# Kernel optimization log

Measured on AMD Instinct MI355X. Metric: run time of the kernel, lower is better.

The kernel has to match this reference:

```python
"""Two-layer hybrid decoder trunk (causal), post-norm with DeepNorm residual scaling.

Each layer:
  z = x @ W_in  (one combined input projection, columns partitioned among all head groups)
  branch A: HGRN2 gated linear recurrence with state expansion (8 heads, 128x128 state), chunkwise
  branch B: multi-scale causal pooling (4 channel groups, windows 2/4/8/16) minus token, per-group map, per-channel scale
  branch C: chunked causal spatial gating unit (gMLP), 8 head groups, 128x128 lower-triangular position mixing
  merge: sum_b sigmoid(gate_b(x)) * (branch_b @ P_b), then one output projection W_out
  x = LN(alpha*x + mix);  x = LN(alpha*x + ConvFFN(x))   (gated MLP, causal depthwise conv width 3)
Inputs: x (BATCH, SEQ, D_MODEL) float32 plus per-layer weights stacked on a leading DEPTH axis.
Output: (BATCH, SEQ, D_MODEL).
"""
import jax, jax.numpy as jnp
from jax import lax
import numpy as np

D_MODEL = 2048
BATCH = 4
SEQ = 2048
DEPTH = 2

HG_HEADS = 8
HG_KDIM = 128
HG_VDIM = 128
HG_WIDTH = HG_HEADS * HG_VDIM
HG_CHUNK = 64
POOL_WINDOWS = (2, 4, 8, 16)
POOL_GROUPS = len(POOL_WINDOWS)
POOL_WIDTH = 1024
POOL_GDIM = POOL_WIDTH // POOL_GROUPS
SG_GROUPS = 8
SG_WIDTH = 1024
SG_GDIM = SG_WIDTH // SG_GROUPS
SG_CHUNK = 128
N_BRANCH = 3
D_FF = 5632
CONV_W = 3
LN_EPS = 1e-5
RMS_EPS = 1e-6
DN_ALPHA = (2 * DEPTH) ** 0.25
DN_BETA = (8 * DEPTH) ** -0.25
IN_WIDTHS = (HG_HEADS * HG_KDIM, HG_HEADS * HG_KDIM, HG_WIDTH, HG_WIDTH,
             POOL_WIDTH, SG_WIDTH, SG_WIDTH, N_BRANCH * D_MODEL)
D_IN = sum(IN_WIDTHS)
IN_SPLITS = tuple(int(c) for c in np.cumsum(IN_WIDTHS)[:-1])


def layer_norm(x, g, b):
    xf = x.astype(jnp.float32)
    mu = jnp.mean(xf, axis=-1, keepdims=True)
    var = jnp.mean(jnp.square(xf - mu), axis=-1, keepdims=True)
    y = (xf - mu) * lax.rsqrt(var + LN_EPS) * g.astype(jnp.float32) + b.astype(jnp.float32)
    return y.astype(x.dtype)


def hgrn2_mixer(q, f_raw, v, og, lb, norm_g):
    """q, f_raw: (B,S,H*K); v, og: (B,S,H*V); lb: (H*K,) lower bound; norm_g: (H*V,)."""
    B, S, _ = v.shape
    dt = v.dtype
    nc = S // HG_CHUNK
    f32 = jnp.float32
    lbf = lb.astype(f32)
    fr = f_raw.astype(f32)
    qf = jax.nn.silu(q.astype(f32))
    log_f = jnp.logaddexp(jnp.log(lbf), jnp.log1p(-lbf) + jax.nn.log_sigmoid(fr))
    kf = (1.0 - lbf) * jax.nn.sigmoid(-fr)
    vf = v.astype(f32)

    def to_chunks(t, d):
        return t.reshape(B, nc, HG_CHUNK, HG_HEADS, d).transpose(1, 0, 3, 2, 4)

    qc, kc, lfc = to_chunks(qf, HG_KDIM), to_chunks(kf, HG_KDIM), to_chunks(log_f, HG_KDIM)
    vc = to_chunks(vf, HG_VDIM)
    causal = jnp.tril(jnp.ones((HG_CHUNK, HG_CHUNK), dtype=bool))

    def step(state, inp):
        q_c, k_c, lf_c, v_c = inp
        b = jnp.cumsum(lf_c, axis=2)
        b_last = b[:, :, -1:, :]
        o_inter = jnp.einsum('bhck,bhkv->bhcv', q_c * jnp.exp(b), state)
        diff = b[:, :, :, None, :] - b[:, :, None, :, :]
        decay = jnp.exp(jnp.where(causal[:, :, None], diff, -jnp.inf))
        scores = jnp.einsum('bhtk,bhtsk,bhsk->bhts', q_c, decay, k_c)
        o = o_inter + jnp.einsum('bhts,bhsv->bhtv', scores, v_c)
        new_state = (jnp.exp(b_last[:, :, 0, :])[..., None] * state
                     + jnp.einsum('bhsk,bhsv->bhkv', k_c * jnp.exp(b_last - b), v_c))
        return new_state, o

    s0 = jnp.zeros((B, HG_HEADS, HG_KDIM, HG_VDIM), f32)
    _, o = lax.scan(step, s0, (qc, kc, lfc, vc))
    o = o.transpose(1, 0, 3, 2, 4).reshape(B, S, HG_HEADS, HG_VDIM)
    o = o * lax.rsqrt(jnp.mean(jnp.square(o), axis=-1, keepdims=True) + RMS_EPS)
    o = o.reshape(B, S, HG_WIDTH) * norm_g.astype(f32) * jax.nn.silu(og.astype(f32))
    return o.astype(dt)


def pool_mixer(p, w_grp, scale):
    """p: (B,S,POOL_WIDTH); w_grp: (G,Cg,Cg); scale: (POOL_WIDTH,)."""
    B, S, _ = p.shape
    dt = p.dtype
    pf = p.astype(jnp.float32).reshape(B, S, POOL_GROUPS, POOL_GDIM)
    cs = jnp.cumsum(pf, axis=1)
    count_base = jnp.arange(1, S + 1, dtype=jnp.float32)
    outs = []
    for g, w in enumerate(POOL_WINDOWS):
        c = cs[:, :, g]
        lagged = jnp.pad(c, ((0, 0), (w, 0), (0, 0)))[:, :S]
        mean = (c - lagged) / jnp.minimum(count_base, float(w))[None, :, None]
        outs.append(mean - pf[:, :, g])
    pooled = jnp.stack(outs, axis=2)
    y = jnp.einsum('bsgc,gcd->bsgd', pooled, w_grp.astype(jnp.float32)).reshape(B, S, POOL_WIDTH)
    return (y * scale.astype(jnp.float32)).astype(dt)


def sgu_mixer(u, v, ln_g, ln_b, w_s, b_s):
    """u, v: (B,S,SG_WIDTH); w_s: (G,T,T) position mixing; b_s: (G,T)."""
    B, S, _ = u.shape
    u = jax.nn.gelu(u)
    v = layer_norm(jax.nn.gelu(v), ln_g, ln_b)
    nc = S // SG_CHUNK
    vc = v.reshape(B, nc, SG_CHUNK, SG_GROUPS, SG_GDIM)
    w = w_s * jnp.tril(jnp.ones((SG_CHUNK, SG_CHUNK), dtype=w_s.dtype))
    mixed = jnp.einsum('gts,bnsgd->bntgd', w, vc) + b_s.T[None, None, :, :, None]
    return u * mixed.reshape(B, S, SG_WIDTH)


def conv_ffn(x, w_up, conv_w, conv_b, w_down):
    """Gated MLP with causal depthwise conv (width CONV_W) on the up-projection."""
    h = x @ w_up
    S = h.shape[1]
    hp = jnp.pad(h, ((0, 0), (CONV_W - 1, 0), (0, 0)))
    acc = conv_b + conv_w[0] * hp[:, 0:S]
    for j in range(1, CONV_W):
        acc = acc + conv_w[j] * hp[:, j:j + S]
    a, b = jnp.split(acc, 2, axis=-1)
    return (jax.nn.silu(a) * b) @ w_down


def setup_inputs(seed: int = 0) -> dict:
    key = jax.random.key(seed)
    ks = jax.random.split(key, 24)
    L = DEPTH

    def nrm(k, shape, scale):
        return jax.random.normal(k, shape, jnp.float32) * scale

    return {
        "x": nrm(ks[0], (BATCH, SEQ, D_MODEL), 1.0),
        "w_in": nrm(ks[1], (L, D_MODEL, D_IN), D_MODEL ** -0.5),
        "hg_lower_bounds": nrm(ks[2], (L, HG_HEADS * HG_KDIM), 0.1),
        "hg_norm_g": 1.0 + nrm(ks[3], (L, HG_WIDTH), 0.02),
        "pool_w": nrm(ks[4], (L, POOL_GROUPS, POOL_GDIM, POOL_GDIM), POOL_GDIM ** -0.5),
        "pool_scale": 1.0 + nrm(ks[5], (L, POOL_WIDTH), 0.02),
        "sg_ln_g": 1.0 + nrm(ks[6], (L, SG_WIDTH), 0.02),
        "sg_ln_b": nrm(ks[7], (L, SG_WIDTH), 0.02),
        "sg_w": nrm(ks[8], (L, SG_GROUPS, SG_CHUNK, SG_CHUNK), 0.5 * SG_CHUNK ** -0.5),
        "sg_b": 1.0 + nrm(ks[9], (L, SG_GROUPS, SG_CHUNK), 0.02),
        "w_hg_proj": nrm(ks[10], (L, HG_WIDTH, D_MODEL), DN_BETA * HG_WIDTH ** -0.5),
        "w_pool_proj": nrm(ks[11], (L, POOL_WIDTH, D_MODEL), DN_BETA * POOL_WIDTH ** -0.5),
        "w_sg_proj": nrm(ks[12], (L, SG_WIDTH, D_MODEL), DN_BETA * SG_WIDTH ** -0.5),
        "w_out": nrm(ks[13], (L, D_MODEL, D_MODEL), DN_BETA * D_MODEL ** -0.5),
        "ln1_g": 1.0 + nrm(ks[14], (L, D_MODEL), 0.02),
        "ln1_b": nrm(ks[15], (L, D_MODEL), 0.02),
        "w_up": nrm(ks[16], (L, D_MODEL, 2 * D_FF), DN_BETA * D_MODEL ** -0.5),
        "conv_w": nrm(ks[17], (L, CONV_W, 2 * D_FF), CONV_W ** -0.5),
        "conv_b": nrm(ks[18], (L, 2 * D_FF), 0.02),
        "w_down": nrm(ks[19], (L, D_FF, D_MODEL), DN_BETA * D_FF ** -0.5),
        "ln2_g": 1.0 + nrm(ks[20], (L, D_MODEL), 0.02),
        "ln2_b": nrm(ks[21], (L, D_MODEL), 0.02),
    }


def reference(x, w_in, hg_lower_bounds, hg_norm_g, pool_w, pool_scale, sg_ln_g, sg_ln_b,
              sg_w, sg_b, w_hg_proj, w_pool_proj, w_sg_proj, w_out, ln1_g, ln1_b,
              w_up, conv_w, conv_b, w_down, ln2_g, ln2_b):
    B, S, D = x.shape
    lb_all = jnp.cumsum(jax.nn.softmax(hg_lower_bounds.astype(jnp.float32), axis=0), axis=0)
    lb_all = lb_all - lb_all[0:1]
    for l in range(DEPTH):
        z = x @ w_in[l]
        q, f_raw, i_in, og, p, u, v, gr = jnp.split(z, IN_SPLITS, axis=-1)
        y_hg = hgrn2_mixer(q, f_raw, i_in, og, lb_all[l], hg_norm_g[l])
        y_pool = pool_mixer(p, pool_w[l], pool_scale[l])
        y_sg = sgu_mixer(u, v, sg_ln_g[l], sg_ln_b[l], sg_w[l], sg_b[l])
        gates = jax.nn.sigmoid(gr.astype(jnp.float32)).astype(x.dtype).reshape(B, S, N_BRANCH, D)
        merged = (gates[:, :, 0] * (y_hg @ w_hg_proj[l])
                  + gates[:, :, 1] * (y_pool @ w_pool_proj[l])
                  + gates[:, :, 2] * (y_sg @ w_sg_proj[l]))
        mix = merged @ w_out[l]
        x = layer_norm(DN_ALPHA * x + mix, ln1_g[l], ln1_b[l])
        x = layer_norm(DN_ALPHA * x + conv_ffn(x, w_up[l], conv_w[l], conv_b[l], w_down[l]),
                       ln2_g[l], ln2_b[l])
    return x
```

## Files before the change

kernel.hip:

```cpp
#include <hip/hip_runtime.h>
#include <hip/hip_cooperative_groups.h>
#include <cstdio>
#include <cstdint>
namespace cg = cooperative_groups;
namespace pg8 {
#define PG8_LAS __attribute__((address_space(3)))
typedef unsigned short bf16_t;
typedef short bf16x8 __attribute__((ext_vector_type(8)));
typedef float f32x4 __attribute__((ext_vector_type(4)));
typedef unsigned u32x4 __attribute__((ext_vector_type(4)));
constexpr int BM = 256, BK = 64, HALF = 128, HTB = HALF * BK * 2  , STAGE_BYTES = 8 * HTB, NXCD = 8, WGM = 8;

__host__ __device__ __forceinline__ int lds_byte(int r, int c) { const int st = (r >> 4) * 2 + (c >> 5), rr = r & 15, cc = c & 31, ob = rr * 64 + cc * 2; return st * 1024 + (ob ^ (((ob >> 9) & 1) << 5)); }
__host__ __device__ __forceinline__ void stage_rc(int b, int& R, int& C) { const int st = b / 1024, sb = b % 1024, swz = sb ^ (((sb >> 9) & 1) << 5); R = (st >> 1) * 16 + swz / 64; C = (st & 1) * 32 + (swz % 64) / 2; }
__host__ __device__ __forceinline__ int perm32(int rho) { const int n = rho >> 4, i = rho & 15; return 8 * (i >> 2) + 4 * n + (i & 3); }

struct Unit { int pm, pn; };
struct Gemm { const bf16_t* A; const bf16_t* Bt; int M, N, K; };

struct StaticOrder {
    int nM, nN, nwg, G, c;
    __host__ __device__ void init(int M, int N, int G_, int c_) { nM = M / BM; nN = N / BM; nwg = nM * nN; G = G_; c = c_; }
    __host__ __device__ bool next(int i, Unit& u) const {
        const long L = (long)i * G + c; if (L >= nwg) return false;
// ... 178 lines not shown
        PG8_WAIT_V(2); PG8_BAR;
        PG8_STAGE(PG8_SB(1, 0), cB + kstep, voffB); PG8_STAGE(PG8_SA(1, 0), cA + kstep, voffA); PG8_STAGE(PG8_SB(1, 1), cB + hstep + kstep, voffB);
        PG8_WAIT_V(6); PG8_BAR;
    } else {
        PG8_STAGE(PG8_SB(0, 0), cB, voffB); PG8_STAGE(PG8_SA(0, 0), cA, voffA); PG8_STAGE(PG8_SB(0, 1), cB + hstep, voffB); PG8_STAGE(PG8_SA(0, 1), cA + hstep, voffA);
        if (wr == 1) PG8_BAR;
        PG8_WAIT_V(4); PG8_BAR;
        PG8_STAGE(PG8_SB(1, 0), cB + kstep, voffB); PG8_STAGE(PG8_SA(1, 0), cA + kstep, voffA); PG8_STAGE(PG8_SB(1, 1), cB + hstep + kstep, voffB);
        PG8_WAIT_V(6); PG8_BAR;
    }
    for (;;) {
        const bool has_next = S.next(ui + 1, nxt);
        const char* nA = has_next ? (const char*)g.A + (size_t)nxt.pm * tstep : cA; const char* nB = has_next ? (const char*)g.Bt + (size_t)nxt.pn * tstep : cB;
        for (int t = 0; t < nt; t += 2) {
            const bool last = (t == nt - 2);
            const char* a1 = cA + (size_t)(t + 1) * kstep;
            const char* a2 = last ? nA : cA + (size_t)(t + 2) * kstep; const char* b2 = last ? nB : cB + (size_t)(t + 2) * kstep;
            const char* a3 = a2 + kstep; const char* b3 = b2 + kstep;
            if (last && has_next) S.a_ready(nxt);
            if constexpr (SP2) {
            PG8_LDB(B0, 0, 0); PG8_LDB(B1, 0, 1); PG8_SCHED; PG8_LDA(At, 0, 0); PG8_STAGE(PG8_SA(1, 1), a1 + hstep, voffA);
            PG8_WAIT_V(8); PG8_WAIT_L(0); PG8_BAR; PG8_MMA(0, 0, At, B0); PG8_MMA(0, 1, At, B1); PG8_BAR; PG8_SCHED;
            PG8_LDA(At, 0, 1); PG8_STAGE(PG8_SB(0, 0), b2, voffB); PG8_STAGE(PG8_SB(0, 1), b2 + hstep, voffB); PG8_STAGE(PG8_SA(0, 0), a2, voffA);
            PG8_WAIT_V(8); PG8_WAIT_L(0); PG8_BAR; PG8_MMA(1, 0, At, B0); PG8_MMA(1, 1, At, B1); PG8_BAR; PG8_SCHED;
            PG8_LDB(B0, 1, 0); PG8_LDB(B1, 1, 1); PG8_SCHED; PG8_LDA(At, 1, 0); PG8_STAGE(PG8_SA(0, 1), a2 + hstep, voffA);
            PG8_WAIT_V(8); PG8_WAIT_L(0); PG8_BAR; PG8_MMA(0, 0, At, B0); PG8_MMA(0, 1, At, B1); PG8_BAR; PG8_SCHED;
            PG8_LDA(At, 1, 1); PG8_STAGE(PG8_SB(1, 0), b3, voffB); PG8_STAGE(PG8_SB(1, 1), b3 + hstep, voffB); PG8_STAGE(PG8_SA(1, 0), a3, voffA);
            PG8_WAIT_V(8); PG8_WAIT_L(0); PG8_BAR; PG8_MMA(1, 0, At, B0); PG8_MMA(1, 1, At, B1); PG8_BAR; PG8_SCHED;
            } else {
            PG8_LDB(B0, 0, 0); PG8_SCHED; PG8_LDA(At, 0, 0); PG8_STAGE(PG8_SA(1, 1), a1 + hstep, voffA);
            PG8_WAIT_L(8); PG8_BAR; PG8_WAIT_L(0); PG8_MMA(0, 0, At, B0); PG8_BAR; PG8_SCHED;
            PG8_LDB(B1, 0, 1); PG8_STAGE(PG8_SB(0, 0), b2, voffB);
            PG8_BAR; PG8_WAIT_L(0); PG8_MMA(0, 1, At, B1); PG8_BAR;
            PG8_LDA(At, 0, 1); PG8_STAGE(PG8_SA(0, 0), a2, voffA);
            PG8_BAR; PG8_WAIT_L(0); PG8_MMA(1, 0, At, B0); PG8_BAR; PG8_SCHED;
            PG8_STAGE(PG8_SB(0, 1), b2 + hstep, voffB);
            PG8_WAIT_V(6); PG8_BAR; PG8_MMA(1, 1, At, B1); PG8_BAR;
            PG8_LDB(B0, 1, 0); PG8_SCHED; PG8_LDA(At, 1, 0); PG8_STAGE(PG8_SA(0, 1), a2 + hstep, voffA);
            PG8_WAIT_L(8); PG8_BAR; PG8_WAIT_L(0); PG8_MMA(0, 0, At, B0); PG8_BAR; PG8_SCHED;
            PG8_LDB(B1, 1, 1); PG8_STAGE(PG8_SB(1, 0), b3, voffB);
            PG8_BAR; PG8_WAIT_L(0); PG8_MMA(0, 1, At, B1); PG8_BAR;
            PG8_LDA(At, 1, 1); PG8_STAGE(PG8_SA(1, 0), a3, voffA);
            PG8_BAR; PG8_WAIT_L(0); PG8_MMA(1, 0, At, B0); PG8_BAR; PG8_SCHED;
            PG8_STAGE(PG8_SB(1, 1), b3 + hstep, voffB);
            PG8_WAIT_V(6); PG8_BAR; PG8_MMA(1, 1, At, B1); PG8_BAR;
            }
        }
        if constexpr (ALIGN_EPI) { if (wr == 0) PG8_BAR; }
        if constexpr (!Epi::AFTER_DRAIN) { E(acc, cur, wr, wc, fr, fq); S.done(cur); }
        if (!has_next) break;
#pragma unroll
        for (int a = 0; a < 2; ++a)
#pragma unroll
            for (int b = 0; b < 2; ++b)
#pragma unroll
                for (int m = 0; m < 4; ++m)
#pragma unroll
                    for (int n = 0; n < 2; ++n) acc[a][b][m][n] = (f32x4){0.f, 0.f, 0.f, 0.f};
        cur = nxt; cA = nA; cB = nB; ++ui;
        if constexpr (ALIGN_EPI) { if (wr == 1) PG8_BAR; }
    }
    PG8_WAIT_V(0);
    if constexpr (!ALIGN_EPI) { if (wr == 0) PG8_BAR; }
    PG8_BAR;
    if constexpr (Epi::AFTER_DRAIN) { E.fused(acc, cur, wr, wc, fr, fq, lds, wid, lane); S.done(cur); }
#undef PG8_SA
#undef PG8_SB
#undef PG8_STAGE
#undef PG8_LDA
#undef PG8_LDB
#undef PG8_MMA
#undef PG8_WAIT_V
#undef PG8_WAIT_L
#undef PG8_BAR
#undef PG8_SCHED
}
}

constexpr int BATCH = 4, SEQ = 2048, D = 2048, M = BATCH * SEQ, DIN = 13312, WID = 1024, DFF = 5632, DFF2 = 11264, DEPTH = 2;
constexpr int ZQ = 0, ZK = 1024, ZV = 2048, ZOG = 3072, ZP = 4096, ZU = 5120, ZSV = 6144, ZG = 7168;
constexpr float LN_EPS = 1e-5f, RMS_EPS = 1e-6f, DN_ALPHA = 1.4142135623730951f;
constexpr int NWAVES = 8, NT = 512;
constexpr size_t MiB = 1u << 20;
constexpr size_t WS_LB = 0, WS_STAT = 64 * 1024, WS_DEC = 1 * MiB;
constexpr size_t WS_W = 2 * MiB, W_IN = 0, W_UP = 52 * MiB, W_DOWN = 96 * MiB, W_OUT = 118 * MiB, W_P = 126 * MiB, W_PW = 138 * MiB, W_SGW = 138 * MiB + 512 * 1024;
constexpr size_t WS_XB = 142 * MiB, WS_Z = 174 * MiB, WS_MIX = 382 * MiB, WS_Y = 510 * MiB, WS_MG = 558 * MiB, WS_T = 590 * MiB, WS_X1F = 654 * MiB, WS_X1B = 718 * MiB, WS_END = 750 * MiB;
constexpr size_t MIX_LF = 0, MIX_UT = 32 * MiB, MIX_ST = 96 * MiB, MIX_G = 0, MIX_TMP = 32 * MiB;
constexpr int LDS_BYTES = 147456;

#define LAS __attribute__((address_space(3)))
typedef unsigned short bf16;
typedef short bf16x8 __attribute__((ext_vector_type(8)));
typedef float f32x4 __attribute__((ext_vector_type(4)));
typedef unsigned u32x4 __attribute__((ext_vector_type(4)));
typedef unsigned u32x2 __attribute__((ext_vector_type(2)));

__device__ __forceinline__ float bf2f(bf16 b) { return __uint_as_float(((unsigned)b) << 16); }
__device__ __forceinline__ unsigned f2bf(float f) { unsigned u = __float_as_uint(f); return (u + 0x7fffu + ((u >> 16) & 1u)) >> 16; }
__device__ __forceinline__ unsigned pk2(float lo, float hi) { return pg8::cvt_pk_bf16(lo, hi); }
__device__ __forceinline__ float blo(unsigned w) { return __uint_as_float(w << 16); }
__device__ __forceinline__ float bhi(unsigned w) { return __uint_as_float(w & 0xffff0000u); }
__device__ __forceinline__ float wave_sum(float v) {
#pragma unroll
    for (int o = 1; o < 64; o <<= 1) v += __shfl_xor(v, o);
    return v;
}
__device__ __forceinline__ bf16x8 lfrag(const LAS bf16* base, int pitch, int row0, int k0, int lane) {
    return *(const LAS bf16x8*)(base + (row0 + (lane & 15)) * pitch + k0 + 8 * (lane >> 4));
}
__device__ __forceinline__ bf16x8 gfrag(const bf16* base, int pitch, int row0, int k0, int lane) {
    return *(const bf16x8*)(base + (size_t)(row0 + (lane & 15)) * pitch + k0 + 8 * (lane >> 4));
}
#define MMA(a, b, c) __builtin_amdgcn_mfma_f32_16x16x32_bf16((a), (b), (c), 0, 0, 0)

__device__ __forceinline__ void transpose_item(const float* W, int K, int N, bf16* WT, LAS float* scr, int item, int lane) {
    const int nblk = N / 32, kb = item / nblk, nb = item % nblk, k0 = 64 * kb, n0 = 32 * nb;
#pragma unroll 8
    for (int i = 0; i < 32; ++i) { const int kk = 2 * i + (lane >> 5); scr[kk * 33 + (lane & 31)] = W[(size_t)(k0 + kk) * N + n0 + (lane & 31)]; }
    asm volatile("s_waitcnt lgkmcnt(0)" ::: "memory");
    const int c = lane & 7;
#pragma unroll
    for (int j = 0; j < 4; ++j) { const int n = (lane >> 3) + 8 * j; const LAS float* s = scr + (8 * c) * 33 + n;
        u32x4 o; o.x = pk2(s[0 * 33], s[1 * 33]); o.y = pk2(s[2 * 33], s[3 * 33]); o.z = pk2(s[4 * 33], s[5 * 33]); o.w = pk2(s[6 * 33], s[7 * 33]);
        *(u32x4*)(WT + (size_t)(n0 + n) * K + k0 + 8 * c) = o; }
    asm volatile("s_waitcnt lgkmcnt(0)" ::: "memory");
}

struct Args { const float* in[22]; float* out; unsigned char* ws; int ph_lo, ph_hi; };

__device__ __forceinline__ void prep_weights(const Args& a, int l, LAS unsigned char* lds, int tid, int lane, int wave) {
    unsigned char* wsw = a.ws + WS_W;
    LAS float* scr = (LAS float*)(lds + wave * 16384);
    const int gw = blockIdx.x * NWAVES + wave, NGW = gridDim.x * NWAVES;
    constexpr int I_IN = (D / 64) * (DIN / 32), I_UP = (D / 64) * (DFF2 / 32), I_DN = (DFF / 64) * (D / 32), I_OUT = (D / 64) * (D / 32), I_P = (WID / 64) * (D / 32), I_PW = (256 / 64) * (256 / 32);
    constexpr int NITEMS = I_IN + I_UP + I_DN + I_OUT + 3 * I_P + 4 * I_PW;
    for (int it = gw; it < NITEMS; it += NGW) {
        int r = it;
        if (r < I_IN) { transpose_item(a.in[1] + (size_t)l * D * DIN, D, DIN, (bf16*)(wsw + W_IN), scr, r, lane); continue; } r -= I_IN;
        if (r < I_UP) { transpose_item(a.in[16] + (size_t)l * D * DFF2, D, DFF2, (bf16*)(wsw + W_UP), scr, r, lane); continue; } r -= I_UP;
        if (r < I_DN) { transpose_item(a.in[19] + (size_t)l * DFF * D, DFF, D, (bf16*)(wsw + W_DOWN), scr, r, lane); continue; } r -= I_DN;
        if (r < I_OUT) { transpose_item(a.in[13] + (size_t)l * D * D, D, D, (bf16*)(wsw + W_OUT), scr, r, lane); continue; } r -= I_OUT;
        if (r < 3 * I_P) { const int br = r / I_P; transpose_item((br == 0 ? a.in[10] : (br == 1 ? a.in[11] : a.in[12])) + (size_t)l * WID * D, WID, D, (bf16*)(wsw + W_P) + (size_t)br * D * WID, scr, r % I_P, lane); continue; } r -= 3 * I_P;
        { const int g = r / I_PW; transpose_item(a.in[4] + ((size_t)l * 4 + g) * 65536, 256, 256, (bf16*)(wsw + W_PW) + (size_t)g * 65536, scr, r % I_PW, lane); }
    }
    const float* sw = a.in[8] + (size_t)l * 8 * 128 * 128; bf16* so = (bf16*)(wsw + W_SGW);
    for (int e = blockIdx.x * NT + tid; e < 8 * 128 * 128; e += gridDim.x * NT) { const int s = e & 127, t = (e >> 7) & 127; so[e] = (bf16)f2bf(s <= t ? sw[e] : 0.f); }
}

__device__ __forceinline__ void ln_rows(const float* T, const float* g, const float* b, float* outF, bf16* outB, int lane, int wave) {
    const int gw = blockIdx.x * NWAVES + wave, NGW = gridDim.x * NWAVES;
    for (int row = gw; row < M; row += NGW) {
        const f32x4* tr = (const f32x4*)(T + (size_t)row * D) + lane;
        f32x4 v[8]; float s = 0.f;
#pragma unroll
        for (int j = 0; j < 8; ++j) { v[j] = tr[64 * j]; s += (v[j][0] + v[j][1]) + (v[j][2] + v[j][3]); }
        const float mean = wave_sum(s) * (1.f / D); float s2 = 0.f;
#pragma unroll
        for (int j = 0; j < 8; ++j) { v[j] = v[j] - mean; s2 += (v[j][0] * v[j][0] + v[j][1] * v[j][1]) + (v[j][2] * v[j][2] + v[j][3] * v[j][3]); }
        const float rstd = 1.0f / sqrtf(wave_sum(s2) * (1.f / D) + LN_EPS);
#pragma unroll
        for (int j = 0; j < 8; ++j) {
            const f32x4 gg = ((const f32x4*)g)[64 * j + lane], bb = ((const f32x4*)b)[64 * j + lane];
            const f32x4 y = v[j] * rstd * gg + bb;
            if (outF) ((f32x4*)(outF + (size_t)row * D))[64 * j + lane] = y;
            if (outB) { u32x2 w; w.x = pk2(y[0], y[1]); w.y = pk2(y[2], y[3]); ((u32x2*)(outB + (size_t)row * D))[64 * j + lane] = w; }
        }
    }
}

__device__ __forceinline__ void sgu_stats(const bf16* Z, float* STAT, int lane, int wave) {
    const int gw = blockIdx.x * NWAVES + wave, NGW = gridDim.x * NWAVES;
    for (int row = gw; row < M; row += NGW) {
        const u32x4* p = (const u32x4*)(Z + (size_t)row * DIN + ZSV) + lane;
        const u32x4 a = p[0], c = p[64];
        float v[16] = {blo(a.x), bhi(a.x), blo(a.y), bhi(a.y), blo(a.z), bhi(a.z), blo(a.w), bhi(a.w), blo(c.x), bhi(c.x), blo(c.y), bhi(c.y), blo(c.z), bhi(c.z), blo(c.w), bhi(c.w)};
        float s = 0.f;
#pragma unroll
        for (int j = 0; j < 16; ++j) s += v[j];
        const float mean = wave_sum(s) * (1.f / 1024.f); float s2 = 0.f;
#pragma unroll
        for (int j = 0; j < 16; ++j) { const float d = v[j] - mean; s2 += d * d; }
        const float rstd = 1.0f / sqrtf(wave_sum(s2) * (1.f / 1024.f) + LN_EPS);
        if (lane == 0) { STAT[2 * row] = mean; STAT[2 * row + 1] = rstd; }
    }
}

__device__ __forceinline__ void hg_pass1(int item, LAS unsigned char* lds, const bf16* Z, const float* LF, float* UT, float* DEC, int tid, int lane, int wave) {
    const int bh = item >> 5, c = item & 31, b = bh >> 3, h = bh & 7, row0 = b * SEQ + c * 64;
    LAS bf16* KT = (LAS bf16*)lds;
    LAS bf16* VT = KT + 128 * 72;
    LAS float* tot = (LAS float*)(VT + 128 * 72);
    const int k = tid & 127, part = tid >> 7, s0 = part * 16;
    float lf[16]; unsigned kv[16], vv[16];
#pragma unroll
    for (int i = 0; i < 16; ++i) { const size_t row = (size_t)(row0 + s0 + i);
        lf[i] = LF[row * 1024 + h * 128 + k]; kv[i] = Z[row * DIN + ZK + h * 128 + k]; vv[i] = Z[row * DIN + ZV + h * 128 + k]; }
#pragma unroll
    for (int i = 1; i < 16; ++i) lf[i] += lf[i - 1];
    tot[part * 128 + k] = lf[15];
    __syncthreads();
    const float t0 = tot[k], t1 = tot[128 + k], t2 = tot[256 + k], t3 = tot[384 + k];
    const float prefix = (part > 0 ? t0 : 0.f) + (part > 1 ? t1 : 0.f) + (part > 2 ? t2 : 0.f);
    const float blast = ((t0 + t1) + t2) + t3;
    unsigned kw[8], vw[8];
#pragma unroll
    for (int i = 0; i < 8; ++i) {
        const float e0 = __expf(blast - (prefix + lf[2 * i])), e1 = __expf(blast - (prefix + lf[2 * i + 1]));
        kw[i] = pk2(bf2f((bf16)kv[2 * i]) * e0, bf2f((bf16)kv[2 * i + 1]) * e1);
        vw[i] = vv[2 * i] | (vv[2 * i + 1] << 16);
// ... 200 lines not shown
    }
    __syncthreads();
    f32x4 acc[8];
#pragma unroll
    for (int n = 0; n < 8; ++n) acc[n] = (f32x4){0.f, 0.f, 0.f, 0.f};
    const bf16* Wg = SGW + (size_t)g * 16384;
#pragma unroll
    for (int ks = 0; ks < 4; ++ks) {
        const bf16x8 bf = gfrag(Wg, 128, 16 * wave, 32 * ks, lane);
#pragma unroll
        for (int n = 0; n < 8; ++n) acc[n] = MMA(lfrag(VT, 136, 16 * n, 32 * ks, lane), bf, acc[n]);
    }
    const int fr = lane & 15, fq = lane >> 4, t = 16 * wave + fr;
    const float bs = sg_b[g * 128 + t];
    const size_t row = (size_t)(row0 + t);
#pragma unroll
    for (int n = 0; n < 8; ++n) {
        const int col = g * 128 + 16 * n + 4 * fq;
        const u32x2 uw = *(const u32x2*)(Z + row * DIN + ZU + col);
        const f32x4 y = {(acc[n][0] + bs) * blo(uw.x), (acc[n][1] + bs) * bhi(uw.x), (acc[n][2] + bs) * blo(uw.y), (acc[n][3] + bs) * bhi(uw.y)};
        u32x2 wv; wv.x = pk2(y[0], y[1]); wv.y = pk2(y[2], y[3]);
        *(u32x2*)(Y + row * WID + col) = wv;
    }
    __syncthreads();
}

__device__ __forceinline__ void conv_gate(const bf16* H, const float* cw, const float* cb, bf16* G, int tid) {
    constexpr int NCG = DFF / 8, RUN = 16, NRUN = M / RUN;
    for (int e = blockIdx.x * NT + tid; e < NCG * NRUN; e += gridDim.x * NT) {
        const int cgi = e % NCG, run = e / NCG, j0 = cgi * 8, r0 = run * RUN, ts0 = r0 & (SEQ - 1);
        float wa[3][8], wb[3][8], ba[8], bb[8];
#pragma unroll
        for (int q = 0; q < 8; ++q) {
#pragma unroll
            for (int i = 0; i < 3; ++i) { wa[i][q] = cw[i * DFF2 + j0 + q]; wb[i][q] = cw[i * DFF2 + DFF + j0 + q]; }
            ba[q] = cb[j0 + q]; bb[q] = cb[DFF + j0 + q];
        }
        float a2[8], a1[8], b2[8], b1[8];
#pragma unroll
        for (int q = 0; q < 8; ++q) { a2[q] = a1[q] = b2[q] = b1[q] = 0.f; }
        if (ts0 >= 2) {
            const u32x4 pa2 = *(const u32x4*)(H + (size_t)(r0 - 2) * DFF2 + j0), pa1 = *(const u32x4*)(H + (size_t)(r0 - 1) * DFF2 + j0);
            const u32x4 pb2 = *(const u32x4*)(H + (size_t)(r0 - 2) * DFF2 + DFF + j0), pb1 = *(const u32x4*)(H + (size_t)(r0 - 1) * DFF2 + DFF + j0);
            a2[0] = blo(pa2.x); a2[1] = bhi(pa2.x); a2[2] = blo(pa2.y); a2[3] = bhi(pa2.y); a2[4] = blo(pa2.z); a2[5] = bhi(pa2.z); a2[6] = blo(pa2.w); a2[7] = bhi(pa2.w);
            a1[0] = blo(pa1.x); a1[1] = bhi(pa1.x); a1[2] = blo(pa1.y); a1[3] = bhi(pa1.y); a1[4] = blo(pa1.z); a1[5] = bhi(pa1.z); a1[6] = blo(pa1.w); a1[7] = bhi(pa1.w);
            b2[0] = blo(pb2.x); b2[1] = bhi(pb2.x); b2[2] = blo(pb2.y); b2[3] = bhi(pb2.y); b2[4] = blo(pb2.z); b2[5] = bhi(pb2.z); b2[6] = blo(pb2.w); b2[7] = bhi(pb2.w);
            b1[0] = blo(pb1.x); b1[1] = bhi(pb1.x); b1[2] = blo(pb1.y); b1[3] = bhi(pb1.y); b1[4] = blo(pb1.z); b1[5] = bhi(pb1.z); b1[6] = blo(pb1.w); b1[7] = bhi(pb1.w);
        }
#pragma unroll 4
        for (int i = 0; i < RUN; ++i) {
            const size_t row = (size_t)(r0 + i);
            const u32x4 pa = *(const u32x4*)(H + row * DFF2 + j0), pb = *(const u32x4*)(H + row * DFF2 + DFF + j0);
            const float a0[8] = {blo(pa.x), bhi(pa.x), blo(pa.y), bhi(pa.y), blo(pa.z), bhi(pa.z), blo(pa.w), bhi(pa.w)};
            const float b0[8] = {blo(pb.x), bhi(pb.x), blo(pb.y), bhi(pb.y), blo(pb.z), bhi(pb.z), blo(pb.w), bhi(pb.w)};
            float o[8];
#pragma unroll
            for (int q = 0; q < 8; ++q) {
                const float ca = ba[q] + wa[0][q] * a2[q] + wa[1][q] * a1[q] + wa[2][q] * a0[q];
                const float cbv = bb[q] + wb[0][q] * b2[q] + wb[1][q] * b1[q] + wb[2][q] * b0[q];
                o[q] = ca * pg8::sigm(ca) * cbv;
                a2[q] = a1[q]; a1[q] = a0[q]; b2[q] = b1[q]; b1[q] = b0[q];
            }
            *(u32x4*)(G + row * DFF + j0) = (u32x4){pk2(o[0], o[1]), pk2(o[2], o[3]), pk2(o[4], o[5]), pk2(o[6], o[7])};
        }
    }
}

__global__ void __launch_bounds__(NT, 2) fwd_kernel(Args a) {
    extern __shared__ __attribute__((aligned(16))) unsigned char lds_raw[];
    LAS unsigned char* lds = (LAS unsigned char*)lds_raw;
    cg::grid_group grid = cg::this_grid();
    const int wave = __builtin_amdgcn_readfirstlane(threadIdx.x >> 6);
    const int lo = a.ph_lo, hi = a.ph_hi, G = gridDim.x, bx = blockIdx.x;
    unsigned char* ws = a.ws;
    float* LB = (float*)(ws + WS_LB); float* STAT = (float*)(ws + WS_STAT); float* DEC = (float*)(ws + WS_DEC);
    bf16* WinT = (bf16*)(ws + WS_W + W_IN); bf16* WupT = (bf16*)(ws + WS_W + W_UP); bf16* WdownT = (bf16*)(ws + WS_W + W_DOWN); bf16* WoutT = (bf16*)(ws + WS_W + W_OUT);
    bf16* PT = (bf16*)(ws + WS_W + W_P); bf16* PWT = (bf16*)(ws + WS_W + W_PW); bf16* SGW = (bf16*)(ws + WS_W + W_SGW);
    bf16* XB = (bf16*)(ws + WS_XB); bf16* Z = (bf16*)(ws + WS_Z); bf16* H = Z;
    float* LF = (float*)(ws + WS_MIX + MIX_LF); float* UT = (float*)(ws + WS_MIX + MIX_UT); bf16* ST = (bf16*)(ws + WS_MIX + MIX_ST);
    bf16* GB = (bf16*)(ws + WS_MIX + MIX_G); float* TMP = (float*)(ws + WS_MIX + MIX_TMP);
    bf16* Yhg = (bf16*)(ws + WS_Y); bf16* Ypool = Yhg + (size_t)M * WID; bf16* Ysg = Ypool + (size_t)M * WID;
    bf16* MG = (bf16*)(ws + WS_MG); float* T = (float*)(ws + WS_T); float* X1F = (float*)(ws + WS_X1F); bf16* X1B = (bf16*)(ws + WS_X1B);

    int ph = 0;
#define OPQ int tid_q = threadIdx.x; asm volatile("" : "+v"(tid_q)); const int tid = tid_q, lane = tid & 63; (void)lane;
#define PH_ON (ph >= lo && ph < hi)
#define PH_NEXT do { ++ph; if (ph > lo && ph < hi) grid.sync(); } while (0)

    for (int l = 0; l < DEPTH; ++l) {
        const float* XF = (l == 0) ? a.in[0] : a.out;
        if (PH_ON) { OPQ
            prep_weights(a, l, lds, tid, lane, wave);
            if (l == 0) {
                const f32x4* x4 = (const f32x4*)a.in[0]; u32x2* xb2 = (u32x2*)XB;
                for (int e = bx * NT + tid; e < M * D / 4; e += G * NT) { const f32x4 v = x4[e]; u32x2 w; w.x = pk2(v[0], v[1]); w.y = pk2(v[2], v[3]); xb2[e] = w; }
                for (int e = bx * NT + tid; e < 1024; e += G * NT) { const float a0 = a.in[2][e], a1 = a.in[2][1024 + e]; LB[e] = 0.f; LB[1024 + e] = 1.0f / (1.0f + expf(a0 - a1)); }
            }
        }
        PH_NEXT;
        if (PH_ON) { OPQ
            pg8::Gemm g{XB, WinT, M, DIN, D}; pg8::StaticOrder S; S.init(M, DIN, G, bx);
            pg8::EpiIn E{Z, LF, LB + l * 1024};
            pg8::gemm_phase<pg8::EpiIn, pg8::StaticOrder, true, true>(lds, g, S, E);
        }
        PH_NEXT;
        if (PH_ON) { OPQ
            for (int it = bx; it < 1024 + 256; it += G) {
                if (it < 1024) hg_pass1(it, lds, Z, LF, UT, DEC, tid, lane, wave);
                else pool_item(it - 1024, lds, Z, PWT, a.in[5] + l * WID, Ypool, tid, lane, wave);
            }
            sgu_stats(Z, STAT, lane, wave);
        }
        PH_NEXT;
        if (PH_ON) { OPQ
            hg_scan(UT, DEC, ST, tid);
            for (int it = bx; it < 512; it += G) sgu_item(it, lds, Z, STAT, SGW, a.in[6] + l * WID, a.in[7] + l * WID, a.in[9] + l * 1024, Ysg, tid, lane, wave);
        }
        PH_NEXT;
        if (PH_ON) { OPQ
            for (int it = bx; it < 1024; it += G) hg_pass3(it, lds, Z, LF, ST, a.in[3] + l * WID, Yhg, tid, lane, wave);
        }
        PH_NEXT;
        if (PH_ON) { OPQ
            pg8::StaticOrder S; S.init(M, D, G, bx);
            { pg8::Gemm g{Yhg, PT, M, D, WID}; pg8::EpiGate<0> E{Z + ZG, TMP, MG}; pg8::gemm_phase<pg8::EpiGate<0>, pg8::StaticOrder, false, true>(lds, g, S, E); }
            { pg8::Gemm g{Ypool, PT + (size_t)D * WID, M, D, WID}; pg8::EpiGate<1> E{Z + ZG + D, TMP, MG}; pg8::gemm_phase<pg8::EpiGate<1>, pg8::StaticOrder, false, true>(lds, g, S, E); }
            { pg8::Gemm g{Ysg, PT + (size_t)2 * D * WID, M, D, WID}; pg8::EpiGate<2> E{Z + ZG + 2 * D, TMP, MG}; pg8::gemm_phase<pg8::EpiGate<2>, pg8::StaticOrder, false, true>(lds, g, S, E); }
        }
        PH_NEXT;
        if (PH_ON) { OPQ
            pg8::Gemm g{MG, WoutT, M, D, D}; pg8::StaticOrder S; S.init(M, D, G, bx);
            pg8::EpiRes E{XF, T, DN_ALPHA};
            pg8::gemm_phase<pg8::EpiRes, pg8::StaticOrder, false, true>(lds, g, S, E);
        }
        PH_NEXT;
        if (PH_ON) { OPQ ln_rows(T, a.in[14] + l * D, a.in[15] + l * D, X1F, X1B, lane, wave); }
        PH_NEXT;
        if (PH_ON) { OPQ
            pg8::Gemm g{X1B, WupT, M, DFF2, D}; pg8::StaticOrder S; S.init(M, DFF2, G, bx);
            pg8::EpiStore E{H, DFF2};
            pg8::gemm_phase<pg8::EpiStore, pg8::StaticOrder, true, true>(lds, g, S, E);
        }
        PH_NEXT;
        if (PH_ON) { OPQ conv_gate(H, a.in[17] + (size_t)l * 3 * DFF2, a.in[18] + (size_t)l * DFF2, GB, tid); }
        PH_NEXT;
        if (PH_ON) { OPQ
            pg8::Gemm g{GB, WdownT, M, D, DFF}; pg8::StaticOrder S; S.init(M, D, G, bx);
            pg8::EpiRes E{X1F, T, DN_ALPHA};
            pg8::gemm_phase<pg8::EpiRes, pg8::StaticOrder, false, true>(lds, g, S, E);
        }
        PH_NEXT;
        if (PH_ON) { OPQ
            ln_rows(T, a.in[20] + l * D, a.in[21] + l * D, a.out, (l + 1 < DEPTH) ? XB : nullptr, lane, wave);
        }
        PH_NEXT;
    }
#undef PH_ON
#undef PH_NEXT
}
constexpr int N_PHASES = DEPTH * 12;

#ifndef MK_MULTI
#define MK_MULTI 0
#endif
extern "C" void kernel_launch(void* const* d_in, const int* in_sizes, int n_in, void* d_out, int out_size, void* d_ws, size_t ws_size, hipStream_t stream) {
    static int grid = 0;
    if (grid == 0) {
        if (n_in != 22 || out_size != M * D || ws_size < WS_END) { fprintf(stderr, "kernel_launch: unexpected shapes (n_in %d, out %d, ws %zu)\n", n_in, out_size, ws_size); grid = -1; return; }
        int dev = 0, cus = 0, per_cu = 0;
        hipGetDevice(&dev); hipDeviceGetAttribute(&cus, hipDeviceAttributeMultiprocessorCount, dev);
        if (hipFuncSetAttribute((const void*)fwd_kernel, hipFuncAttributeMaxDynamicSharedMemorySize, LDS_BYTES) != hipSuccess) { fprintf(stderr, "kernel_launch: hipFuncSetAttribute failed\n"); grid = -1; return; }
        hipOccupancyMaxActiveBlocksPerMultiprocessor(&per_cu, (const void*)fwd_kernel, NT, LDS_BYTES);
        (void)hipGetLastError();
        if (per_cu < 1) per_cu = 1;
        grid = cus * 1;
        fprintf(stderr, "kernel_launch: cus %d per_cu %d grid %d\n", cus, per_cu, grid);
    }
    if (grid < 0) return;
    Args a{};
    for (int i = 0; i < 22; ++i) a.in[i] = (const float*)d_in[i];
    a.out = (float*)d_out; a.ws = (unsigned char*)d_ws;
#if MK_MULTI
    for (int p = 0; p < N_PHASES; ++p) { a.ph_lo = p; a.ph_hi = p + 1; hipLaunchKernelGGL(fwd_kernel, dim3(grid), dim3(NT), LDS_BYTES, stream, a); }
#else
    a.ph_lo = 0; a.ph_hi = N_PHASES;
    void* args[] = {&a};
    hipError_t e = hipLaunchCooperativeKernel((const void*)fwd_kernel, dim3(grid), dim3(NT), args, LDS_BYTES, stream);
    if (e != hipSuccess) fprintf(stderr, "cooperative launch failed: %s (grid %d)\n", hipGetErrorString(e), grid);
#endif
}
```

Before: 3.699 ms.

## Replace cooperative grid.sync with hierarchical per-XCD atomic barrier

Replaces grid.sync between phases with a two-level barrier: blocks arrive on a per-XCD counter, and the last arriver on each XCD joins a top-level counter across XCDs, so cross-die atomics are reduced to one per XCD. The first sync still uses grid.sync and then registers each block's XCD id to size the per-XCD groups. The change also adds REP_MASK/SYNC_REP macros for repeating phases and syncs, which default to off. The new barrier adds spin timeouts and depends on correct fence semantics; a fault there could hurt correctness or cause a hang.

After: 3.235 ms. 12.6% less time.

```diff
diff --git a/kernel.hip b/kernel.hip
--- a/kernel.hip
+++ b/kernel.hip
@@ -284,7 +284,7 @@
 constexpr float LN_EPS = 1e-5f, RMS_EPS = 1e-6f, DN_ALPHA = 1.4142135623730951f;
 constexpr int NWAVES = 8, NT = 512;
 constexpr size_t MiB = 1u << 20;
-constexpr size_t WS_LB = 0, WS_STAT = 64 * 1024, WS_DEC = 1 * MiB;
+constexpr size_t WS_LB = 0, WS_BAR = 16 * 1024, WS_STAT = 64 * 1024, WS_DEC = 1 * MiB;
 constexpr size_t WS_W = 2 * MiB, W_IN = 0, W_UP = 52 * MiB, W_DOWN = 96 * MiB, W_OUT = 118 * MiB, W_P = 126 * MiB, W_PW = 138 * MiB, W_SGW = 138 * MiB + 512 * 1024;
 constexpr size_t WS_XB = 142 * MiB, WS_Z = 174 * MiB, WS_MIX = 382 * MiB, WS_Y = 510 * MiB, WS_MG = 558 * MiB, WS_T = 590 * MiB, WS_X1F = 654 * MiB, WS_X1B = 718 * MiB, WS_END = 750 * MiB;
 constexpr size_t MIX_LF = 0, MIX_UT = 32 * MiB, MIX_ST = 96 * MiB, MIX_G = 0, MIX_TMP = 32 * MiB;
@@ -327,6 +327,75 @@
         *(u32x4*)(WT + (size_t)(n0 + n) * K + k0 + 8 * c) = o; }
     asm volatile("s_waitcnt lgkmcnt(0)" ::: "memory");
 }
+
+#define XB_TMO      128
+#define XB_XCNT(j)  (256  + 64 * (j))
+#define XB_XSUB(j)  (1280 + 64 * (j))
+#define XB_XGEN(j)  (2304 + 64 * (j))
+#define XB_TOP      3328
+#define XB_TOPGEN   3392
+#define XCD_BAR_WORDS 3456
+#define XB_SPIN_CAP (1u << 18)
+
+__device__ __forceinline__ unsigned xb_ld(unsigned* p)              { return __hip_atomic_load(p, __ATOMIC_RELAXED, __HIP_MEMORY_SCOPE_AGENT); }
+__device__ __forceinline__ unsigned xb_add(unsigned* p, unsigned v) { return __hip_atomic_fetch_add(p, v, __ATOMIC_RELAXED, __HIP_MEMORY_SCOPE_AGENT); }
+__device__ __forceinline__ unsigned xb_xcc_id() { return (unsigned)__builtin_amdgcn_s_getreg((3 << 11) | 20) & 0xFu; }
+#define XB_SPIN(cond, bar) do { unsigned _sp = 0; while (cond) { __builtin_amdgcn_s_sleep(1); \
+    if ((++_sp & 255u) == 0u) { if (xb_ld(&(bar)[XB_TMO])) break; if (_sp > XB_SPIN_CAP) { atomicAdd(&(bar)[XB_TMO], 1u); break; } } } } while (0)
+
+struct XcdBarrier {
+    unsigned* bar; unsigned x;
+    volatile LAS unsigned* st;
+};
+
+__device__ __forceinline__ XcdBarrier xcd_barrier_post(unsigned* bar, volatile LAS unsigned* st) {
+    XcdBarrier b; b.bar = bar; b.x = xb_xcc_id(); b.st = st;
+    if (threadIdx.x == 0) (void)xb_add(&bar[XB_XCNT(b.x)], 1u);
+    return b;
+}
+__device__ __forceinline__ void xcd_barrier_complete(unsigned* bar, unsigned x, unsigned& nloc, unsigned& nx) {
+    const unsigned G = gridDim.x * gridDim.y * gridDim.z;
+    unsigned sum, cnt, mine, sp = 0u;
+    for (;;) {
+        sum = 0u; cnt = 0u; mine = 0u;
+#pragma unroll
+        for (unsigned j = 0; j < 16; ++j) { const unsigned c = xb_ld(&bar[XB_XCNT(j)]); sum += c; cnt += (c > 0u) ? 1u : 0u; mine = (j == x) ? c : mine; }
+        if (sum == G) break;
+        __builtin_amdgcn_s_sleep(1);
+        if ((++sp & 255u) == 0u) { if (xb_ld(&bar[XB_TMO])) break; if (sp > XB_SPIN_CAP) { atomicAdd(&bar[XB_TMO], 1u); break; } }
+    }
+    nloc = mine > 0u ? mine : 1u; nx = cnt > 0u ? cnt : 1u;
+}
+
+__device__ __forceinline__ void xcd_barrier(const XcdBarrier& b) {
+    asm volatile("s_waitcnt vmcnt(0)" ::: "memory");
+    __syncthreads();
+    if (threadIdx.x == 0) {
+        unsigned* bar = b.bar;
+        __builtin_amdgcn_s_waitcnt(0);
+        unsigned nloc = b.st[0], nx = b.st[1];
+        if (nloc == 0u) { xcd_barrier_complete(bar, b.x, nloc, nx); b.st[0] = nloc; b.st[1] = nx; }
+        const unsigned old = xb_add(&bar[XB_XSUB(b.x)], 1u);
+        const unsigned gen = old / nloc;
+        if (old + 1u == (gen + 1u) * nloc) {
+            __builtin_amdgcn_fence(__ATOMIC_RELEASE, "agent");
+            asm volatile("s_waitcnt vmcnt(0)" ::: "memory");
+            const unsigned og = xb_add(&bar[XB_TOP], 1u);
+            const unsigned tg = og / nx;
+            if (og + 1u == (tg + 1u) * nx) xb_add(&bar[XB_TOPGEN], 1u);
+            else XB_SPIN(xb_ld(&bar[XB_TOPGEN]) == tg, bar);
+            __builtin_amdgcn_fence(__ATOMIC_ACQUIRE, "agent");
+            xb_add(&bar[XB_XGEN(b.x)], 1u);
+            asm volatile("s_waitcnt vmcnt(0)" ::: "memory");
+        } else {
+            XB_SPIN(xb_ld(&bar[XB_XGEN(b.x)]) == gen, bar);
+            __builtin_amdgcn_fence(__ATOMIC_ACQUIRE, "agent");
+            asm volatile("s_waitcnt vmcnt(0)" ::: "memory");
+        }
+    }
+    __syncthreads();
+}
+
 
 struct Args { const float* in[22]; float* out; unsigned char* ws; int ph_lo, ph_hi; };
 
@@ -693,14 +762,28 @@
     bf16* Yhg = (bf16*)(ws + WS_Y); bf16* Ypool = Yhg + (size_t)M * WID; bf16* Ysg = Ypool + (size_t)M * WID;
     bf16* MG = (bf16*)(ws + WS_MG); float* T = (float*)(ws + WS_T); float* X1F = (float*)(ws + WS_X1F); bf16* X1B = (bf16*)(ws + WS_X1B);
 
+    volatile LAS unsigned* MISC = (volatile LAS unsigned*)(lds + 131072);
+    if (threadIdx.x < 64) MISC[threadIdx.x] = 0u;
+    unsigned* barw = (unsigned*)(ws + WS_BAR);
+    if (lo == 0 && bx == 0) { for (int u = threadIdx.x; u < XCD_BAR_WORDS; u += NT) __hip_atomic_store(barw + u, 0u, __ATOMIC_RELAXED, __HIP_MEMORY_SCOPE_AGENT); }
+    __syncthreads();
+    XcdBarrier xbar; xbar.bar = barw; xbar.x = 0; xbar.st = MISC + 8;
     int ph = 0;
 #define OPQ int tid_q = threadIdx.x; asm volatile("" : "+v"(tid_q)); const int tid = tid_q, lane = tid & 63; (void)lane;
-#define PH_ON (ph >= lo && ph < hi)
-#define PH_NEXT do { ++ph; if (ph > lo && ph < hi) grid.sync(); } while (0)
+#ifndef REP_MASK
+#define REP_MASK 0
+#endif
+#define PH_ON (ph >= lo && ph < hi) for (int rep_ = 0, nrep_ = 1 + ((REP_MASK >> (ph % 12)) & 1); rep_ < nrep_; ++rep_)
+#ifndef SYNC_REP
+#define SYNC_REP 1
+#endif
+#define PH_NEXT do { ++ph; if (ph > lo && ph < hi) { for (int sr_ = 0; sr_ < SYNC_REP; ++sr_) { \
+        if (ph == lo + 1 && sr_ == 0) { grid.sync(); xbar = xcd_barrier_post(barw, MISC + 8); }     \
+        else xcd_barrier(xbar); } } } while (0)
 
     for (int l = 0; l < DEPTH; ++l) {
         const float* XF = (l == 0) ? a.in[0] : a.out;
-        if (PH_ON) { OPQ
+        if PH_ON { OPQ
             prep_weights(a, l, lds, tid, lane, wave);
             if (l == 0) {
                 const f32x4* x4 = (const f32x4*)a.in[0]; u32x2* xb2 = (u32x2*)XB;
@@ -709,13 +792,13 @@
             }
         }
         PH_NEXT;
-        if (PH_ON) { OPQ
+        if PH_ON { OPQ
             pg8::Gemm g{XB, WinT, M, DIN, D}; pg8::StaticOrder S; S.init(M, DIN, G, bx);
             pg8::EpiIn E{Z, LF, LB + l * 1024};
             pg8::gemm_phase<pg8::EpiIn, pg8::StaticOrder, true, true>(lds, g, S, E);
         }
         PH_NEXT;
-        if (PH_ON) { OPQ
+        if PH_ON { OPQ
             for (int it = bx; it < 1024 + 256; it += G) {
                 if (it < 1024) hg_pass1(it, lds, Z, LF, UT, DEC, tid, lane, wave);
                 else pool_item(it - 1024, lds, Z, PWT, a.in[5] + l * WID, Ypool, tid, lane, wave);
@@ -723,45 +806,45 @@
             sgu_stats(Z, STAT, lane, wave);
         }
         PH_NEXT;
-        if (PH_ON) { OPQ
+        if PH_ON { OPQ
             hg_scan(UT, DEC, ST, tid);
             for (int it = bx; it < 512; it += G) sgu_item(it, lds, Z, STAT, SGW, a.in[6] + l * WID, a.in[7] + l * WID, a.in[9] + l * 1024, Ysg, tid, lane, wave);
         }
         PH_NEXT;
-        if (PH_ON) { OPQ
+        if PH_ON { OPQ
             for (int it = bx; it < 1024; it += G) hg_pass3(it, lds, Z, LF, ST, a.in[3] + l * WID, Yhg, tid, lane, wave);
         }
         PH_NEXT;
-        if (PH_ON) { OPQ
+        if PH_ON { OPQ
             pg8::StaticOrder S; S.init(M, D, G, bx);
             { pg8::Gemm g{Yhg, PT, M, D, WID}; pg8::EpiGate<0> E{Z + ZG, TMP, MG}; pg8::gemm_phase<pg8::EpiGate<0>, pg8::StaticOrder, false, true>(lds, g, S, E); }
             { pg8::Gemm g{Ypool, PT + (size_t)D * WID, M, D, WID}; pg8::EpiGate<1> E{Z + ZG + D, TMP, MG}; pg8::gemm_phase<pg8::EpiGate<1>, pg8::StaticOrder, false, true>(lds, g, S, E); }
             { pg8::Gemm g{Ysg, PT + (size_t)2 * D * WID, M, D, WID}; pg8::EpiGate<2> E{Z + ZG + 2 * D, TMP, MG}; pg8::gemm_phase<pg8::EpiGate<2>, pg8::StaticOrder, false, true>(lds, g, S, E); }
         }
         PH_NEXT;
-        if (PH_ON) { OPQ
+        if PH_ON { OPQ
             pg8::Gemm g{MG, WoutT, M, D, D}; pg8::StaticOrder S; S.init(M, D, G, bx);
             pg8::EpiRes E{XF, T, DN_ALPHA};
             pg8::gemm_phase<pg8::EpiRes, pg8::StaticOrder, false, true>(lds, g, S, E);
         }
         PH_NEXT;
-        if (PH_ON) { OPQ ln_rows(T, a.in[14] + l * D, a.in[15] + l * D, X1F, X1B, lane, wave); }
-        PH_NEXT;
-        if (PH_ON) { OPQ
+        if PH_ON { OPQ ln_rows(T, a.in[14] + l * D, a.in[15] + l * D, X1F, X1B, lane, wave); }
+        PH_NEXT;
+        if PH_ON { OPQ
             pg8::Gemm g{X1B, WupT, M, DFF2, D}; pg8::StaticOrder S; S.init(M, DFF2, G, bx);
             pg8::EpiStore E{H, DFF2};
             pg8::gemm_phase<pg8::EpiStore, pg8::StaticOrder, true, true>(lds, g, S, E);
         }
         PH_NEXT;
-        if (PH_ON) { OPQ conv_gate(H, a.in[17] + (size_t)l * 3 * DFF2, a.in[18] + (size_t)l * DFF2, GB, tid); }
-        PH_NEXT;
-        if (PH_ON) { OPQ
+        if PH_ON { OPQ conv_gate(H, a.in[17] + (size_t)l * 3 * DFF2, a.in[18] + (size_t)l * DFF2, GB, tid); }
+        PH_NEXT;
+        if PH_ON { OPQ
             pg8::Gemm g{GB, WdownT, M, D, DFF}; pg8::StaticOrder S; S.init(M, D, G, bx);
             pg8::EpiRes E{X1F, T, DN_ALPHA};
             pg8::gemm_phase<pg8::EpiRes, pg8::StaticOrder, false, true>(lds, g, S, E);
         }
         PH_NEXT;
-        if (PH_ON) { OPQ
+        if PH_ON { OPQ
             ln_rows(T, a.in[20] + l * D, a.in[21] + l * D, a.out, (l + 1 < DEPTH) ? XB : nullptr, lane, wave);
         }
         PH_NEXT;
```
